# Kernel optimization log

Measured on AMD Instinct MI355X. Metric: run time of the kernel, lower is better.

## Reference

```python
import numpy as np
import jax
import jax.numpy as jnp
from jax import lax

D_MODEL = 1024
BATCH = 8
SEQ = 2048
DEPTH = 2

CTX_LEN = 256
GRID_W = 64
MIX_DIM = D_MODEL
HEAD_DIM = 64
NA_DIM = MIX_DIM // 2
NA_HEADS = NA_DIM // HEAD_DIM
NA_WIN_ROWS = 8
NA_WIN_COLS = 16
POOL_DIM = MIX_DIM // 4
POOL_WINDOWS = (2, 4, 8, 16)
POOL_GROUPS = len(POOL_WINDOWS)
POOL_GROUP_DIM = POOL_DIM // POOL_GROUPS
ML_DIM = MIX_DIM // 4
ML_HEADS = ML_DIM // HEAD_DIM
ML_CHUNK = 64
ML_CONV_W = 5
ML_N_GATES = 4 * ML_HEADS
IN_COLS = 3 * NA_DIM + POOL_DIM + 4 * ML_DIM + ML_N_GATES
PEER_KEYS = 128
PEER_EXPERTS = PEER_KEYS * PEER_KEYS
PEER_HEADS = 8
PEER_TOPK = 16
PEER_DKEY = 256
PEER_BLOCK = 128
ROPE_BASE = 10000.0
EPS = 1e-6


def _rms(x, g):
    xf = x.astype(jnp.float32)
    y = xf * lax.rsqrt(jnp.mean(xf * xf, axis=-1, keepdims=True) + EPS)
    return (y * g.astype(jnp.float32)).astype(x.dtype)


def _heads(u, n_heads):
    return u.reshape(u.shape[:-1] + (n_heads, HEAD_DIM))


def _split_cols(p):
    sizes = (NA_DIM, NA_DIM, NA_DIM, POOL_DIM, ML_DIM, ML_DIM, ML_DIM, ML_DIM, ML_N_GATES)
    offs = np.cumsum(sizes)[:-1].tolist()
    return jnp.split(p, offs, axis=-1)


def _na_latent(q, k, v, k_ctx, v_ctx, rpb):
    B, S, H, d = q.shape
    R = S // GRID_W
    KR = min(NA_WIN_ROWS, R)
    qg = q.reshape(B, R, GRID_W, H, d)
    kg = k.reshape(B, R, GRID_W, H, d)
    vg = v.reshape(B, R, GRID_W, H, d)
    r = jnp.arange(R)
    r0 = jnp.clip(r - KR // 2, 0, R - KR)
    rows = r0[:, None] + jnp.arange(KR)[None, :]
    k_strip = kg[:, rows]
    v_strip = vg[:, rows]
    cq = jnp.arange(GRID_W)
    c0 = jnp.clip(cq - NA_WIN_COLS // 2, 0, GRID_W - NA_WIN_COLS)
    in_win = (cq[None, :] >= c0[:, None]) & (cq[None, :] < c0[:, None] + NA_WIN_COLS)
    br = rows - r[:, None] + (NA_WIN_ROWS - 1)
    bc = jnp.clip(cq[None, :] - cq[:, None] + (NA_WIN_COLS - 1), 0, 2 * NA_WIN_COLS - 2)
    bias = rpb[:, br[:, None, :, None], bc[None, :, None, :]]
    bias = jnp.transpose(bias, (1, 0, 2, 3, 4)).astype(jnp.float32)
    scale = HEAD_DIM ** -0.5
    s_win = jnp.einsum('brwhd,brkxhd->brhwkx', qg, k_strip).astype(jnp.float32) * scale + bias
    s_win = jnp.where(in_win[:, None, :], s_win, -jnp.inf).reshape(B, R, H, GRID_W, KR * GRID_W)
    s_ctx = jnp.einsum('brwhd,bchd->brhwc', qg, k_ctx).astype(jnp.float32) * scale
    p = jax.nn.softmax(jnp.concatenate([s_win, s_ctx], axis=-1), axis=-1).astype(v.dtype)
    p_win = p[..., :KR * GRID_W].reshape(B, R, H, GRID_W, KR, GRID_W)
    p_ctx = p[..., KR * GRID_W:]
    o = jnp.einsum('brhwkx,brkxhd->brwhd', p_win, v_strip) + jnp.einsum('brhwc,bchd->brwhd', p_ctx, v_ctx)
    return o.reshape(B, S, H * d)


def _na_context(q, k, v):
    s = jnp.einsum('bqhd,bkhd->bhqk', q, k).astype(jnp.float32) * HEAD_DIM ** -0.5
    p = jax.nn.softmax(s, axis=-1).astype(v.dtype)
    o = jnp.einsum('bhqk,bkhd->bqhd', p, v)
    return o.reshape(o.shape[:2] + (NA_DIM,))


def _pool_mix(u, pool_w, pool_scale):
    B, T, _ = u.shape
    ug = u.reshape(B, T, POOL_GROUPS, POOL_GROUP_DIM)
    csum = jnp.concatenate([jnp.zeros((B, 1, POOL_GROUPS, POOL_GROUP_DIM), jnp.float32),
                            jnp.cumsum(ug.astype(jnp.float32), axis=1)], axis=1)
    t = jnp.arange(T)
    outs = []
    for gi, w in enumerate(POOL_WINDOWS):
        lo = jnp.clip(t - w // 2, 0, T - 1)
        hi = jnp.clip(t + (w - w // 2 - 1), 0, T - 1)
        total = csum[:, hi + 1, gi] - csum[:, lo, gi]
        cnt = (hi - lo + 1).astype(jnp.float32)[None, :, None]
        outs.append(total / cnt)
    pooled = jnp.stack(outs, axis=2).astype(u.dtype) - ug
    mixed = jnp.einsum('btgc,gcd->btgd', pooled, pool_w)
    return mixed.reshape(B, T, POOL_DIM) * pool_scale


def _dwconv(u, w):
    C = u.shape[-1]
    return lax.conv_general_dilated(u, w[:, None, :].astype(u.dtype), window_strides=(1,), padding='SAME',
                                    dimension_numbers=('NWC', 'WIO', 'NWC'), feature_group_count=C)


def _axial_rope(T):
    t = jnp.arange(T)
    row = (t // GRID_W).astype(jnp.float32)
    col = (t % GRID_W).astype(jnp.float32)
    nf = HEAD_DIM // 4
    inv = ROPE_BASE ** (-jnp.arange(nf, dtype=jnp.float32) / nf)
    ang = jnp.stack([row[:, None] * inv, col[:, None] * inv], axis=1)
    return jnp.cos(ang), jnp.sin(ang)


def _apply_rope(x, cos, sin):
    xs = x.reshape(x.shape[:-1] + (2, 2, HEAD_DIM // 4))
    a, b = xs[..., 0, :], xs[..., 1, :]
    out = jnp.stack([a * cos - b * sin, a * sin + b * cos], axis=-2)
    return out.reshape(x.shape)


def _mlstm_inputs(uq, uk, uv, ug, conv_w, gate_b, rope):
    qk = jax.nn.silu(_dwconv(jnp.concatenate([uq, uk], axis=-1), conv_w))
    q, k = jnp.split(qk, 2, axis=-1)
    to_h = lambda u: jnp.moveaxis(_heads(u, ML_HEADS).astype(jnp.float32), 2, 1)
    q, k, v = to_h(q), to_h(k), to_h(uv)
    if rope is not None:
        q = _apply_rope(q, *rope)
        k = _apply_rope(k, *rope)
    k = k * HEAD_DIM ** -0.5
    g = ug.astype(jnp.float32) + gate_b.astype(jnp.float32)
    g = jnp.moveaxis(g.reshape(g.shape[:2] + (4, ML_HEADS)), (2, 3), (0, 2))
    gates = (g[0], jax.nn.log_sigmoid(g[1]), g[2], jax.nn.log_sigmoid(g[3]))
    return q, k, v, gates


def _mlstm_chunked(q, k, v, log_i, log_f, state):
    B, H, T, d = q.shape
    L = min(ML_CHUNK, T)
    nc = T // L

    def chunks(a):
        return jnp.moveaxis(a.reshape(a.shape[:2] + (nc, L) + a.shape[3:]), 2, 0)

    lower = jnp.tril(jnp.ones((L, L), dtype=bool))

    def step(carry, inp):
        C, n, m = carry
        qc, kc, vc, ic, fc = inp
        b = jnp.cumsum(fc, axis=-1)
        log_d = jnp.where(lower, b[..., :, None] - b[..., None, :] + ic[..., None, :], -jnp.inf)
        inter = b + m[..., None]
        m_t = jnp.maximum(inter, jnp.max(log_d, axis=-1))
        w_intra = jnp.einsum('bhtd,bhsd->bhts', qc, kc) * jnp.exp(log_d - m_t[..., None])
        w_inter = jnp.exp(inter - m_t)
        num = jnp.einsum('bhts,bhsd->bhtd', w_intra, vc) + w_inter[..., None] * jnp.einsum('bhtd,bhde->bhte', qc, C)
        den = jnp.sum(w_intra, axis=-1) + w_inter * jnp.einsum('bhtd,bhd->bht', qc, n)
        h = num / jnp.maximum(jnp.abs(den), jnp.exp(-m_t))[..., None]
        b_last = b[..., -1]
        log_w = b_last[..., None] - b + ic
        m_new = jnp.maximum(b_last + m, jnp.max(log_w, axis=-1))
        w_s = jnp.exp(log_w - m_new[..., None])
        decay = jnp.exp(b_last + m - m_new)
        C_new = decay[..., None, None] * C + jnp.einsum('bhs,bhsd,bhse->bhde', w_s, kc, vc)
        n_new = decay[..., None] * n + jnp.einsum('bhs,bhsd->bhd', w_s, kc)
        return (C_new, n_new, m_new), h

    state, h = lax.scan(step, state, (chunks(q), chunks(k), chunks(v), chunks(log_i), chunks(log_f)))
    return jnp.moveaxis(h, 0, 2).reshape(B, H, T, d), state


def _mlstm_out(h, uo, norm_g):
    hf = h * lax.rsqrt(jnp.mean(h * h, axis=-1, keepdims=True) + EPS)
    hf = jnp.moveaxis(hf, 1, 2).reshape(h.shape[0], h.shape[2], ML_DIM)
    return (hf * norm_g.astype(jnp.float32)).astype(uo.dtype) * jax.nn.sigmoid(uo)


def _token_mix(xn, hn, w_in, ml_gate_b, na_q_g, na_k_g, na_rpb, pool_w, pool_scale, ml_conv, ml_norm_g,
               need_ctx_out):
    lq, lk, lv, lpool, lmq, lmk, lmv, lmo, lmg = _split_cols(xn @ w_in)
    cq, ck, cv, cpool, cmq, cmk, cmv, cmo, cmg = _split_cols(hn @ w_in)
    qn = lambda u: _rms(_heads(u, NA_HEADS), na_q_g)
    kn = lambda u: _rms(_heads(u, NA_HEADS), na_k_g)
    k_ctx, v_ctx = kn(ck), _heads(cv, NA_HEADS)
    na_lat = _na_latent(qn(lq), kn(lk), _heads(lv, NA_HEADS), k_ctx, v_ctx, na_rpb)
    pool_lat = _pool_mix(lpool, pool_w, pool_scale)
    T = xn.shape[1]
    ql, kl, vl, gl = _mlstm_inputs(lmq, lmk, lmv, lmg, ml_conv, ml_gate_b, _axial_rope(T))
    qc, kc, vc, gc = _mlstm_inputs(cmq, cmk, cmv, cmg, ml_conv, ml_gate_b, None)
    B = xn.shape[0]
    zero = (jnp.zeros((B, ML_HEADS, HEAD_DIM, HEAD_DIM), jnp.float32),
            jnp.zeros((B, ML_HEADS, HEAD_DIM), jnp.float32),
            jnp.zeros((B, ML_HEADS), jnp.float32))
    fl = lambda a: jnp.flip(a, axis=2)
    h_cf, st_f = _mlstm_chunked(qc, kc, vc, gc[0], gc[1], zero)
    h_cb, st_b = _mlstm_chunked(fl(qc), fl(kc), fl(vc), fl(gc[2]), fl(gc[3]), zero)
    h_lf, _ = _mlstm_chunked(ql, kl, vl, gl[0], gl[1], st_f)
    h_lb, _ = _mlstm_chunked(fl(ql), fl(kl), fl(vl), fl(gl[2]), fl(gl[3]), st_b)
    ml_lat = _mlstm_out(h_lf + fl(h_lb), lmo, ml_norm_g)
    y_lat = jnp.concatenate([na_lat, pool_lat, ml_lat], axis=-1)
    if not need_ctx_out:
        return y_lat, None
    na_ctx = _na_context(qn(cq), k_ctx, v_ctx)
    pool_ctx = _pool_mix(cpool, pool_w, pool_scale)
    ml_ctx = _mlstm_out(h_cf + fl(h_cb), cmo, ml_norm_g)
    y_ctx = jnp.concatenate([na_ctx, pool_ctx, ml_ctx], axis=-1)
    return y_lat, y_ctx


def _peer(xn, wq, sub_keys, u_tab, v_tab):
    B, T, D = xn.shape
    n = B * T
    tok = xn.reshape(n, D)
    q = (tok @ wq).reshape(n, PEER_HEADS, 2, PEER_DKEY // 2).astype(jnp.float32)
    s = jnp.einsum('nhpd,hpkd->nhpk', q, sub_keys.astype(jnp.float32))
    s1, i1 = lax.top_k(s[:, :, 0], PEER_TOPK)
    s2, i2 = lax.top_k(s[:, :, 1], PEER_TOPK)
    cand_s = (s1[..., :, None] + s2[..., None, :]).reshape(n, PEER_HEADS, PEER_TOPK * PEER_TOPK)
    cand_i = (i1[..., :, None] * PEER_KEYS + i2[..., None, :]).reshape(n, PEER_HEADS, PEER_TOPK * PEER_TOPK)
    top_s, pos = lax.top_k(cand_s, PEER_TOPK)
    idx = jnp.take_along_axis(cand_i, pos, axis=-1)
    gate = jax.nn.softmax(top_s, axis=-1).astype(xn.dtype)
    nb = n // PEER_BLOCK

    def block(args):
        xb, ib, gb = args
        u_e = u_tab[ib]
        v_e = v_tab[ib]
        a = jax.nn.gelu(jnp.einsum('nd,nhkd->nhk', xb, u_e)) * gb
        return jnp.einsum('nhk,nhkd->nd', a, v_e)

    out = lax.map(block, (tok.reshape(nb, PEER_BLOCK, D),
# ... rest of the reference not shown
```

## Files before the change

kernel.hip:

```cpp
#include <hip/hip_runtime.h>
#include <hip/hip_cooperative_groups.h>
#include <cstdio>
namespace cg = cooperative_groups;

#ifndef MEGA
#define MEGA 1
#endif

typedef unsigned short u16;
typedef __attribute__((ext_vector_type(8))) short bf16x8;
typedef __attribute__((ext_vector_type(4))) float f32x4;

#define ML_ROWS 16384
#define MC_ROWS 2048
#define MT_ROWS 18432
#define INC 2832
#define INC_PAD 2944
#define SLOT 4480
#define SMEM_BYTES 69632
#define NPHASES 25

struct P {
  const float *x, *c, *ctx, *c_ctx, *w_ada, *b_ada, *norm1_g, *w_in, *ml_gate_b, *na_q_g, *na_k_g, *na_rpb,
      *pool_w, *pool_scale, *ml_conv, *ml_norm_g, *w_out, *norm2_g, *peer_wq, *peer_keys, *peer_u, *peer_v;
  float* out;
  u16 *WinT, *WoutT, *WsT, *Ub, *Vb;
  float* mod;
  u16* xn;
  u16* U;
  float* MQK;
  u16* Y;
  float* S;
  float* G;
  float* mst;
  float* hc;
  u16* VT;
  u16* VTm;
  signed char* xq;
  float* sx;
  float* su;
  float* slist;
  int* elist;
  float* glist;
  float* hp;
  unsigned* bar;
  long long ph_lo, ph_hi;
};

__device__ __forceinline__ u16 f2bf(float f) {
  unsigned u = __float_as_uint(f);
  u += 0x7fffu + ((u >> 16) & 1u);
  return (u16)(u >> 16);
}
__device__ __forceinline__ float bf2f(u16 h) { return __uint_as_float(((unsigned)h) << 16); }
__device__ __forceinline__ float bflo(unsigned u) { return __uint_as_float(u << 16); }
__device__ __forceinline__ float bfhi(unsigned u) { return __uint_as_float(u & 0xffff0000u); }
__device__ __forceinline__ unsigned pack2(float a, float b) { return (unsigned)f2bf(a) | ((unsigned)f2bf(b) << 16); }
__device__ __forceinline__ unsigned q8pack(float a, float b, float c, float d) {
  int qa = __float2int_rn(a), qb = __float2int_rn(b), qc = __float2int_rn(c), qd = __float2int_rn(d);
  return (unsigned)(qa & 0xff) | ((unsigned)(qb & 0xff) << 8) | ((unsigned)(qc & 0xff) << 16) | ((unsigned)(qd & 0xff) << 24);
}
__device__ __forceinline__ float wave_sum(float v) {
#pragma unroll
  for (int o = 32; o; o >>= 1) v += __shfl_xor(v, o);
  return v;
}
__device__ __forceinline__ void wave_argmax(float& v, int& i) {
#pragma unroll
  for (int o = 32; o; o >>= 1) {
    float ov = __shfl_xor(v, o);
    int oi = __shfl_xor(i, o);
    if (ov > v || (ov == v && oi < i)) { v = ov; i = oi; }
  }
}
__device__ __forceinline__ float sigmoidf_(float x) { return 1.f / (1.f + __expf(-x)); }
__device__ __forceinline__ float siluf_(float x) { return x / (1.f + __expf(-x)); }

#define XB_TMO      128
#define XB_XCNT(j)  (256  + 64 * (j))
#define XB_XSUB(j)  (1280 + 64 * (j))
#define XB_XGEN(j)  (2304 + 64 * (j))
#define XB_TOP      3328
#define XB_TOPGEN   3392
#define XCD_BAR_WORDS 3456
#define XB_SPIN_CAP (1u << 18)
#define LAS __attribute__((address_space(3)))
__device__ __forceinline__ unsigned xb_ld(unsigned* p)              { return __hip_atomic_load(p, __ATOMIC_RELAXED, __HIP_MEMORY_SCOPE_AGENT); }
__device__ __forceinline__ unsigned xb_add(unsigned* p, unsigned v) { return __hip_atomic_fetch_add(p, v, __ATOMIC_RELAXED, __HIP_MEMORY_SCOPE_AGENT); }
__device__ __forceinline__ unsigned xb_xcc_id() { return (unsigned)__builtin_amdgcn_s_getreg((3 << 11) | 20) & 0xFu; }
#define XB_SPIN(cond, bar) do { unsigned _sp = 0; while (cond) { __builtin_amdgcn_s_sleep(1); \
    if ((++_sp & 255u) == 0u) { if (xb_ld(&(bar)[XB_TMO])) break; if (_sp > XB_SPIN_CAP) { atomicAdd(&(bar)[XB_TMO], 1u); break; } } } } while (0)
struct XcdBarrier { unsigned* bar; unsigned x; volatile LAS unsigned* st; };
__device__ __forceinline__ XcdBarrier xcd_barrier_post(unsigned* bar, volatile LAS unsigned* st) {
    XcdBarrier b; b.bar = bar; b.x = xb_xcc_id(); b.st = st;
    if (threadIdx.x == 0) (void)xb_add(&bar[XB_XCNT(b.x)], 1u);
    return b;
}
__device__ __forceinline__ void xcd_barrier_complete(unsigned* bar, unsigned x, unsigned& nloc, unsigned& nx) {
    const unsigned G = gridDim.x * gridDim.y * gridDim.z;
    unsigned sum, cnt, mine, sp = 0u;
    for (;;) {
        sum = 0u; cnt = 0u; mine = 0u;
#pragma unroll
        for (unsigned j = 0; j < 16; ++j) { const unsigned c = xb_ld(&bar[XB_XCNT(j)]); sum += c; cnt += (c > 0u) ? 1u : 0u; mine = (j == x) ? c : mine; }
        if (sum == G) break;
        __builtin_amdgcn_s_sleep(1);
        if ((++sp & 255u) == 0u) { if (xb_ld(&bar[XB_TMO])) break; if (sp > XB_SPIN_CAP) { atomicAdd(&bar[XB_TMO], 1u); break; } }
    }
    nloc = mine > 0u ? mine : 1u; nx = cnt > 0u ? cnt : 1u;
}
__device__ __forceinline__ void xcd_barrier(const XcdBarrier& b) {
    asm volatile("s_waitcnt vmcnt(0)" ::: "memory");
    __syncthreads();
    if (threadIdx.x == 0) {
        unsigned* bar = b.bar;
        __builtin_amdgcn_s_waitcnt(0);
        unsigned nloc = b.st[0], nx = b.st[1];
        if (nloc == 0u) { xcd_barrier_complete(bar, b.x, nloc, nx); b.st[0] = nloc; b.st[1] = nx; }
        const unsigned old = xb_add(&bar[XB_XSUB(b.x)], 1u);
        const unsigned gen = old / nloc;
        if (old + 1u == (gen + 1u) * nloc) {
            __builtin_amdgcn_fence(__ATOMIC_RELEASE, "agent");
            asm volatile("s_waitcnt vmcnt(0)" ::: "memory");
            const unsigned og = xb_add(&bar[XB_TOP], 1u);
            const unsigned tg = og / nx;
            if (og + 1u == (tg + 1u) * nx) xb_add(&bar[XB_TOPGEN], 1u);
            else XB_SPIN(xb_ld(&bar[XB_TOPGEN]) == tg, bar);
            __builtin_amdgcn_fence(__ATOMIC_ACQUIRE, "agent");
            xb_add(&bar[XB_XGEN(b.x)], 1u);
            asm volatile("s_waitcnt vmcnt(0)" ::: "memory");
        } else {
            XB_SPIN(xb_ld(&bar[XB_XGEN(b.x)]) == gen, bar);
            __builtin_amdgcn_fence(__ATOMIC_ACQUIRE, "agent");
            asm volatile("s_waitcnt vmcnt(0)" ::: "memory");
        }
    }
    __syncthreads();
}

__device__ __forceinline__ void transpose_item(const float* __restrict__ src, int N, u16* __restrict__ dst, int kt, int nt, float* tl) {
  const int tid = threadIdx.x;
#pragma unroll 4
  for (int i = 0; i < 16; i++) {
    int idx = tid + 256 * i;
    int kk = idx >> 6, nn = idx & 63;
    int n = nt * 64 + nn;
    float v = (n < N) ? src[(size_t)(kt * 64 + kk) * N + n] : 0.f;
    tl[kk * 65 + nn] = v;
  }
  __syncthreads();
#pragma unroll 4
  for (int i = 0; i < 16; i++) {
    int idx = tid + 256 * i;
    int nn = idx >> 6, kk = idx & 63;
    dst[(size_t)(nt * 64 + nn) * 1024 + kt * 64 + kk] = f2bf(tl[kk * 65 + nn]);
  }
  __syncthreads();
}

__device__ __forceinline__ void wst_item(const P& p, int it, float* sm) {
  const int tid = threadIdx.x;
  int l = it >> 8, hp = (it >> 4) & 15, dt = it & 15;
  float* As = sm;
  float* Ks = sm + 64 * 33;
  const float* wq = p.peer_wq + (size_t)l * 1024 * 2048;
  const float* keys = p.peer_keys + ((size_t)l * 16 + hp) * 128 * 128;
  int d = tid & 63, cg_ = tid >> 6;
  float acc[32];
#pragma unroll
  for (int c = 0; c < 32; c++) acc[c] = 0.f;
  for (int jc = 0; jc < 4; jc++) {
    __syncthreads();
#pragma unroll
    for (int i = 0; i < 8; i++) {
      int idx = tid + 256 * i;
      int dd = idx >> 5, j = idx & 31;
      As[dd * 33 + j] = wq[(size_t)(dt * 64 + dd) * 2048 + hp * 128 + jc * 32 + j];
    }
#pragma unroll
    for (int i = 0; i < 16; i++) {
      int idx = tid + 256 * i;
      int k = idx >> 5, j = idx & 31;
      Ks[k * 33 + j] = keys[k * 128 + jc * 32 + j];
    }
    __syncthreads();
    for (int j = 0; j < 32; j++) {
      float a = As[d * 33 + j];
#pragma unroll
      for (int c = 0; c < 32; c++) acc[c] += a * Ks[(cg_ * 32 + c) * 33 + j];
    }
  }
  u16* dst = p.WsT + (size_t)l * 2048 * 1024;
#pragma unroll
  for (int c = 0; c < 32; c++) dst[(size_t)(hp * 128 + cg_ * 32 + c) * 1024 + dt * 64 + d] = f2bf(acc[c]);
  __syncthreads();
}

__device__ __forceinline__ void mod_item(const P& p, int it, float* sm) {
  const int tid = threadIdx.x;
  int l = it / 96, cc = it % 96;
  float* sc = sm;
  float* red = sm + 9216;
  for (int idx = tid; idx < 9216; idx += 256) {
    int r = idx >> 10, k = idx & 1023;
    float v = (r < 8) ? p.c[r * 1024 + k] : p.c_ctx[k];
    sc[idx] = siluf_(v);
  }
  __syncthreads();
  int cl = tid & 63, kg = tid >> 6;
  int col = cc * 64 + cl;
  float acc[9];
#pragma unroll
  for (int r = 0; r < 9; r++) acc[r] = 0.f;
  const float* wa = p.w_ada + (size_t)l * 1024 * 6144;
#pragma unroll 16
  for (int k = kg * 256; k < kg * 256 + 256; k++) {
    float w = wa[(size_t)k * 6144 + col];
#pragma unroll
    for (int r = 0; r < 9; r++) acc[r] += sc[r * 1024 + k] * w;
  }
#pragma unroll
  for (int r = 0; r < 9; r++) red[(kg * 9 + r) * 64 + cl] = acc[r];
  __syncthreads();
  if (kg == 0) {
    float bb = p.b_ada[l * 6144 + col];
#pragma unroll
    for (int r = 0; r < 9; r++) {
      float s = red[(0 * 9 + r) * 64 + cl] + red[(1 * 9 + r) * 64 + cl] + red[(2 * 9 + r) * 64 + cl] + red[(3 * 9 + r) * 64 + cl];
      p.mod[(size_t)(l * 9 + r) * 6144 + col] = s + bb;
    }
  }
  __syncthreads();
}

__device__ __forceinline__ void phase_prologue(const P& p, char* smem) {
  float* sm = (float*)smem;
  const int tid = threadIdx.x;
  const int N_A = 2 * 16 * 46, N_B = 2 * 16 * 16, N_C = 512, N_D = 192, N_E = 4096;
  const int total = N_A + N_B + N_C + N_D + N_E;
  for (int item = blockIdx.x; item < total; item += gridDim.x) {
    int it = item;
    if (it < N_D) { mod_item(p, it, sm); continue; }
    it -= N_D;
    if (it < N_C) { wst_item(p, it, sm); continue; }
    it -= N_C;
    if (it < N_A) {
      int l = it / (16 * 46), r = it % (16 * 46);
      transpose_item(p.w_in + (size_t)l * 1024 * INC, INC, p.WinT + (size_t)l * INC_PAD * 1024, r / 46, r % 46, sm);
      continue;
    }
    it -= N_A;
    if (it < N_B) {
      int l = it >> 8, r = it & 255;
      transpose_item(p.w_out + (size_t)l * 1024 * 1024, 1024, p.WoutT + (size_t)l * 1024 * 1024, r >> 4, r & 15, sm);
      continue;
    }
    it -= N_B;
    {
      if ((it >> 11) == 0) {
        const int lane_ = tid & 63, w_ = tid >> 6;
        const int chunk_ = it & 2047;
#pragma unroll
        for (int rr = 0; rr < 4; rr++) {
          const int R = chunk_ * 16 + w_ * 4 + rr;
          const float4* src = (const float4*)(p.peer_u + (size_t)R * 1024 + lane_ * 16);
          float4 v0 = src[0], v1 = src[1], v2 = src[2], v3 = src[3];
          float mx = fmaxf(fmaxf(fmaxf(fabsf(v0.x), fabsf(v0.y)), fmaxf(fabsf(v0.z), fabsf(v0.w))), fmaxf(fmaxf(fabsf(v1.x), fabsf(v1.y)), fmaxf(fabsf(v1.z), fabsf(v1.w))));
          mx = fmaxf(mx, fmaxf(fmaxf(fmaxf(fabsf(v2.x), fabsf(v2.y)), fmaxf(fabsf(v2.z), fabsf(v2.w))), fmaxf(fmaxf(fabsf(v3.x), fabsf(v3.y)), fmaxf(fabsf(v3.z), fabsf(v3.w)))));
#pragma unroll
          for (int o = 32; o; o >>= 1) mx = fmaxf(mx, __shfl_xor(mx, o));
          const float inv = mx > 0.f ? 127.f / mx : 0.f;
          uint4 o;
          o.x = q8pack(v0.x * inv, v0.y * inv, v0.z * inv, v0.w * inv);
          o.y = q8pack(v1.x * inv, v1.y * inv, v1.z * inv, v1.w * inv);
          o.z = q8pack(v2.x * inv, v2.y * inv, v2.z * inv, v2.w * inv);
          o.w = q8pack(v3.x * inv, v3.y * inv, v3.z * inv, v3.w * inv);
          const unsigned ll = (unsigned)R >> 14, ee = (unsigned)R & 16383u;
          size_t off = ((size_t)((ll * 8u + (unsigned)(lane_ >> 3)) * 16384u + ee)) * 128 + (lane_ & 7) * 16;
          *(uint4*)((unsigned char*)p.Ub + off) = o;
          if (lane_ == 0) p.su[R] = mx * (1.f / 127.f);
        }
        continue;
      }
      int tab = it >> 11;
      int chunk = it & 2047;
      const float scl = tab ? 8.f : 64.f;
      const float4* src = (const float4*)(tab ? p.peer_v : p.peer_u) + (size_t)chunk * 4096;
      unsigned char* dstb = (unsigned char*)(tab ? p.Vb : p.Ub);
#pragma unroll
      for (int i = 0; i < 4; i++) {
        int q = i * 256 + tid;
        float4 v0 = src[q * 4 + 0], v1 = src[q * 4 + 1], v2 = src[q * 4 + 2], v3 = src[q * 4 + 3];
        uint4 o;
        int w_;
        w_ = __builtin_amdgcn_cvt_pk_fp8_f32(v0.x * scl, v0.y * scl, 0, false);
        w_ = __builtin_amdgcn_cvt_pk_fp8_f32(v0.z * scl, v0.w * scl, w_, true);
        o.x = (unsigned)w_;
        w_ = __builtin_amdgcn_cvt_pk_fp8_f32(v1.x * scl, v1.y * scl, 0, false);
        w_ = __builtin_amdgcn_cvt_pk_fp8_f32(v1.z * scl, v1.w * scl, w_, true);
        o.y = (unsigned)w_;
        w_ = __builtin_amdgcn_cvt_pk_fp8_f32(v2.x * scl, v2.y * scl, 0, false);
        w_ = __builtin_amdgcn_cvt_pk_fp8_f32(v2.z * scl, v2.w * scl, w_, true);
        o.z = (unsigned)w_;
        w_ = __builtin_amdgcn_cvt_pk_fp8_f32(v3.x * scl, v3.y * scl, 0, false);
        w_ = __builtin_amdgcn_cvt_pk_fp8_f32(v3.z * scl, v3.w * scl, w_, true);
        o.w = (unsigned)w_;
        {
          unsigned G = (unsigned)chunk * 1024u + (unsigned)q;
          unsigned ll = G >> 20, ee = (G >> 6) & 16383u, cgp = G & 63u;
          size_t off = ((size_t)((ll * 8u + (cgp >> 3)) * 16384u + ee)) * 128 + (cgp & 7u) * 16;
          *(uint4*)(dstb + off) = o;
        }
      }
    }
  }
}

__device__ __forceinline__ void phase_norm(const P& p, int l, int which) {
  const int tid = threadIdx.x, lane = tid & 63, w = tid >> 6;
  const int nrows = (which == 2 && l == 1) ? ML_ROWS : MT_ROWS;
  const float* g = (which == 1 ? p.norm1_g : p.norm2_g) + l * 1024;
  for (int item = blockIdx.x; item * 4 < nrows; item += gridDim.x) {
    int row = item * 4 + w;
// ... 503 lines not shown
  for (int item = blockIdx.x; item < total; item += gridDim.x) {
    if (item < N_MLB) mlB_item(p, item);
    else attn_item(p, l, ATT_SPLIT + item - N_MLB, (float*)smem);
  }
}

__device__ __forceinline__ void mlB_item(const P& p, int item) {
  const int tid = threadIdx.x;
  int seq = item / 17, ech = item - seq * 17;
  int el = ech * 256 + tid;
  if (el >= 4160) return;
  float* base = p.mst + (size_t)(seq * 36) * SLOT;
  float loc[36], bl[36], ml[36];
#pragma unroll
  for (int j = 0; j < 36; j++) {
    loc[j] = base[(size_t)j * SLOT + el];
    bl[j] = base[(size_t)j * SLOT + 4160];
    ml[j] = base[(size_t)j * SLOT + 4161];
  }
  float m = 0.f, val = 0.f;
#pragma unroll
  for (int j = 0; j < 36; j++) {
    base[(size_t)j * SLOT + el] = val;
    if (el == 0) base[(size_t)j * SLOT + 4162] = m;
    float mn = fmaxf(bl[j] + m, ml[j]);
    val = __expf(bl[j] + m - mn) * val + __expf(ml[j] - mn) * loc[j];
    m = mn;
  }
}

__device__ __forceinline__ bf16x8 pack8(float4 a, float4 b) {
  union { bf16x8 v; unsigned u[4]; } r;
  r.u[0] = pack2(a.x, a.y); r.u[1] = pack2(a.z, a.w); r.u[2] = pack2(b.x, b.y); r.u[3] = pack2(b.z, b.w);
  return r.v;
}
__device__ __forceinline__ void phase_mlC(const P& p, int l, char* smem) {
  const int tid = threadIdx.x, lane = tid & 63, w = tid >> 6, q = lane & 15, quad = lane >> 4;
  const u16* mqk = (const u16*)p.MQK;
  const int nch = (l == 0) ? 36 : 32;
  const int total = 32 * nch;
  const int mrow = (q >> 2) * 8 + (q & 3);
  for (int item = blockIdx.x; item < total; item += gridDim.x) {
    int bh = item / nch, c = item % nch + (l == 0 ? 0 : 4);
    int b = bh >> 2, h = bh & 3;
    const int rowbase = (c < 4) ? (ML_ROWS + b * 256 + c * 64) : (b * 2048 + (c - 4) * 64);
    const int tau_t = w * 16 + q;
    const int trow = rowbase + tau_t;
    const bf16x8 bq0 = *(const bf16x8*)(mqk + (size_t)trow * 512 + h * 64 + quad * 8);
    const bf16x8 bq1 = *(const bf16x8*)(mqk + (size_t)trow * 512 + h * 64 + 32 + quad * 8);
    const u16* vt = (c < 4) ? (p.VTm + VTM_CTX_OFF + (size_t)((b * 4 + h) * 64 + q) * 256 + c * 64 + quad * 8)
                            : (p.VTm + (size_t)((b * 4 + h) * 64 + q) * 2048 + (c - 4) * 64 + quad * 8);
    const size_t vstr = (c < 4) ? (size_t)16 * 256 : (size_t)16 * 2048;
    f32x4 hs[4];
#pragma unroll
    for (int et = 0; et < 4; et++) hs[et] = (f32x4){0.f, 0.f, 0.f, 0.f};
#pragma unroll 1
    for (int dir = 0; dir < 2; dir++) {
      int j = dir ? (c < 4 ? 3 - c : 4 + 31 - (c - 4)) : c;
      const float* slot = p.mst + (size_t)(((b * 4 + h) * 2 + dir) * 36 + j) * SLOT;
      const int pt = dir ? 63 - tau_t : tau_t;
      const float m0 = slot[4162];
      const float bt = slot[4224 + pt];
      const float mt = bt + fmaxf(m0, slot[4352 + pt]);
      const float winter = __expf(bt + m0 - mt);
      f32x4 aw[4], ac[4];
#pragma unroll
      for (int et = 0; et < 4; et++) { aw[et] = (f32x4){0.f, 0.f, 0.f, 0.f}; ac[et] = (f32x4){0.f, 0.f, 0.f, 0.f}; }
      float dsum = 0.f;
#pragma unroll
      for (int kb = 0; kb < 2; kb++) {
        float wv[8];
#pragma unroll
        for (int T = 0; T < 2; T++) {
          const u16* kp = mqk + (size_t)(rowbase + kb * 32 + mrow + T * 4) * 512 + 256 + h * 64 + quad * 8;
          bf16x8 a0 = *(const bf16x8*)kp;
          bf16x8 a1 = *(const bf16x8*)(kp + 32);
          f32x4 sacc = (f32x4){0.f, 0.f, 0.f, 0.f};
          sacc = __builtin_amdgcn_mfma_f32_16x16x32_bf16(a0, bq0, sacc, 0, 0, 0);
          sacc = __builtin_amdgcn_mfma_f32_16x16x32_bf16(a1, bq1, sacc, 0, 0, 0);
#pragma unroll
          for (int rr = 0; rr < 4; rr++) {
            int tau_s = kb * 32 + quad * 8 + T * 4 + rr;
            int ps = dir ? 63 - tau_s : tau_s;
            bool valid = dir ? (tau_s >= tau_t) : (tau_s <= tau_t);
            float cs = slot[4288 + ps];
            float v = valid ? sacc[rr] * __expf(bt - mt + cs) : 0.f;
            wv[T * 4 + rr] = v;
            dsum += v;
          }
        }
        union { bf16x8 v; unsigned u[4]; } pk;
        pk.u[0] = pack2(wv[0], wv[1]); pk.u[1] = pack2(wv[2], wv[3]); pk.u[2] = pack2(wv[4], wv[5]); pk.u[3] = pack2(wv[6], wv[7]);
#pragma unroll
        for (int et = 0; et < 4; et++) {
          bf16x8 av = *(const bf16x8*)(vt + et * vstr + kb * 32);
          aw[et] = __builtin_amdgcn_mfma_f32_16x16x32_bf16(av, pk.v, aw[et], 0, 0, 0);
        }
      }
#pragma unroll
      for (int et = 0; et < 4; et++) {
        const float* cp = slot + (et * 16 + q) * 64 + quad * 8;
        bf16x8 c0 = pack8(*(const float4*)cp, *(const float4*)(cp + 4));
        bf16x8 c1 = pack8(*(const float4*)(cp + 32), *(const float4*)(cp + 36));
        ac[et] = __builtin_amdgcn_mfma_f32_16x16x32_bf16(c0, bq0, ac[et], 0, 0, 0);
        ac[et] = __builtin_amdgcn_mfma_f32_16x16x32_bf16(c1, bq1, ac[et], 0, 0, 0);
      }
      float qn = 0.f;
      {
        const float* np_ = slot + 4096 + quad * 8;
        float4 n0 = *(const float4*)np_, n1 = *(const float4*)(np_ + 4), n2 = *(const float4*)(np_ + 32), n3 = *(const float4*)(np_ + 36);
        union { bf16x8 v; unsigned u[4]; } q0, q1;
        q0.v = bq0; q1.v = bq1;
        qn += bflo(q0.u[0]) * n0.x + bfhi(q0.u[0]) * n0.y + bflo(q0.u[1]) * n0.z + bfhi(q0.u[1]) * n0.w;
        qn += bflo(q0.u[2]) * n1.x + bfhi(q0.u[2]) * n1.y + bflo(q0.u[3]) * n1.z + bfhi(q0.u[3]) * n1.w;
        qn += bflo(q1.u[0]) * n2.x + bfhi(q1.u[0]) * n2.y + bflo(q1.u[1]) * n2.z + bfhi(q1.u[1]) * n2.w;
        qn += bflo(q1.u[2]) * n3.x + bfhi(q1.u[2]) * n3.y + bflo(q1.u[3]) * n3.z + bfhi(q1.u[3]) * n3.w;
      }
      qn += __shfl_xor(qn, 16);
      qn += __shfl_xor(qn, 32);
      dsum += __shfl_xor(dsum, 16);
      dsum += __shfl_xor(dsum, 32);
      float den = dsum + winter * qn;
      float ih = 1.f / fmaxf(fabsf(den), __expf(-mt));
#pragma unroll
      for (int et = 0; et < 4; et++)
#pragma unroll
        for (int rr = 0; rr < 4; rr++) hs[et][rr] += (aw[et][rr] + winter * ac[et][rr]) * ih;
    }
    float ss = 0.f;
#pragma unroll
    for (int et = 0; et < 4; et++)
#pragma unroll
      for (int rr = 0; rr < 4; rr++) ss += hs[et][rr] * hs[et][rr];
    ss += __shfl_xor(ss, 16);
    ss += __shfl_xor(ss, 32);
    float rs = rsqrtf(ss * (1.f / 64.f) + 1e-6f);
#pragma unroll
    for (int et = 0; et < 4; et++) {
      int e0 = h * 64 + et * 16 + quad * 4;
      uint2 uo = *(const uint2*)(p.U + (size_t)trow * INC + 2560 + e0);
      float4 ng = *(const float4*)(p.ml_norm_g + l * 256 + e0);
      float o0 = hs[et][0] * rs * ng.x * sigmoidf_(bflo(uo.x));
      float o1 = hs[et][1] * rs * ng.y * sigmoidf_(bfhi(uo.x));
      float o2 = hs[et][2] * rs * ng.z * sigmoidf_(bflo(uo.y));
      float o3 = hs[et][3] * rs * ng.w * sigmoidf_(bfhi(uo.y));
      uint2 ov;
      ov.x = pack2(o0, o1);
      ov.y = pack2(o2, o3);
      *(uint2*)(p.Y + (size_t)trow * 1024 + 768 + e0) = ov;
    }
  }
}

typedef __attribute__((ext_vector_type(2))) float f32x2;
__device__ __forceinline__ float gelu_tanh(float x) {
  float u = 0.7978845608028654f * (x + 0.044715f * x * x * x);
  float th = 1.f - 2.f / (1.f + __expf(2.f * u));
  return 0.5f * x * (1.f + th);
}
__device__ __forceinline__ float dot16_fp8(const f32x2* xr, uint4 v) {
  f32x2 s = __builtin_amdgcn_cvt_pk_f32_fp8((int)v.x, false) * xr[0];
  s += __builtin_amdgcn_cvt_pk_f32_fp8((int)v.x, true) * xr[1];
  s += __builtin_amdgcn_cvt_pk_f32_fp8((int)v.y, false) * xr[2];
  s += __builtin_amdgcn_cvt_pk_f32_fp8((int)v.y, true) * xr[3];
  s += __builtin_amdgcn_cvt_pk_f32_fp8((int)v.z, false) * xr[4];
  s += __builtin_amdgcn_cvt_pk_f32_fp8((int)v.z, true) * xr[5];
  s += __builtin_amdgcn_cvt_pk_f32_fp8((int)v.w, false) * xr[6];
  s += __builtin_amdgcn_cvt_pk_f32_fp8((int)v.w, true) * xr[7];
  return s.x + s.y;
}
__device__ __forceinline__ void axpy16_fp8(f32x2* acc, float a, uint4 v) {
  f32x2 av = (f32x2){a, a};
  acc[0] += av * __builtin_amdgcn_cvt_pk_f32_fp8((int)v.x, false);
  acc[1] += av * __builtin_amdgcn_cvt_pk_f32_fp8((int)v.x, true);
  acc[2] += av * __builtin_amdgcn_cvt_pk_f32_fp8((int)v.y, false);
  acc[3] += av * __builtin_amdgcn_cvt_pk_f32_fp8((int)v.y, true);
  acc[4] += av * __builtin_amdgcn_cvt_pk_f32_fp8((int)v.z, false);
  acc[5] += av * __builtin_amdgcn_cvt_pk_f32_fp8((int)v.z, true);
  acc[6] += av * __builtin_amdgcn_cvt_pk_f32_fp8((int)v.w, false);
  acc[7] += av * __builtin_amdgcn_cvt_pk_f32_fp8((int)v.w, true);
}

__device__ __forceinline__ unsigned fkey(float f) {
  unsigned u = __float_as_uint(f);
  return (u & 0x80000000u) ? ~u : (u | 0x80000000u);
}
__device__ __forceinline__ int mbcnt64(unsigned long long m) {
  return __builtin_amdgcn_mbcnt_hi((unsigned)(m >> 32), __builtin_amdgcn_mbcnt_lo((unsigned)m, 0));
}
#define WAVE_LDS_FENCE() do { __builtin_amdgcn_fence(__ATOMIC_RELEASE, "wavefront"); __builtin_amdgcn_wave_barrier(); __builtin_amdgcn_fence(__ATOMIC_ACQUIRE, "wavefront"); } while (0)

#define RADIX_BODY(COUNT)                                                                  \
  unsigned pf = 0;                                                                         \
  int bit = 31;                                                                            \
  bool done = false;                                                                       \
  {                                                                                        \
    unsigned c = 0xC1000000u;                                                \
    int n = COUNT;                                                                         \
    n = __builtin_amdgcn_readfirstlane(n);                                                 \
    if (n < 16) {                                                                          \
      _Pragma("unroll 1") for (c = 0xC0800000u; c >= 0xBE800000u; c -= 0x00800000u) {      \
        n = COUNT;                                                                         \
        n = __builtin_amdgcn_readfirstlane(n);                                             \
        if (n >= 16) { pf = c; bit = 22; done = (n == 16); break; }                        \
      }                                                                                    \
    }                                                                                      \
  }                                                                                        \
  if (!done) {                                                                             \
    _Pragma("unroll 1") for (; bit >= 0; --bit) {                                          \
      const unsigned c = pf | (1u << bit);                                                 \
      int n = COUNT;                                                                       \
      n = __builtin_amdgcn_readfirstlane(n);                                               \
      if (n >= 16) { pf = c; if (n == 16) break; }                                         \
    }                                                                                      \
  }                                                                                        \
  return (unsigned)__builtin_amdgcn_readfirstlane((int)pf);
__device__ __forceinline__ unsigned radix_thr2(unsigned k0, unsigned k1) {
  RADIX_BODY((__popcll(__ballot(k0 >= c)) + __popcll(__ballot(k1 >= c))))
}
__device__ __forceinline__ unsigned radix_thr4(unsigned k0, unsigned k1, unsigned k2, unsigned k3) {
  RADIX_BODY((__popcll(__ballot(k0 >= c)) + __popcll(__ballot(k1 >= c)) + __popcll(__ballot(k2 >= c)) + __popcll(__ballot(k3 >= c))))
}
__device__ __forceinline__ void phase_peer_topk(const P& p, int l, char* smem) {
  const int tid = threadIdx.x, lane = tid & 63, w = tid >> 6;
  float* wl = (float*)smem + w * 512;
  float* cs = wl;
  int* ci = (int*)(wl + 32);
  int* el = (int*)(wl + 64);
  float* sl = wl + 192;
  const int nrows = (l == 1) ? ML_ROWS : MT_ROWS;
  const int nw = gridDim.x * 4;
  for (int row = blockIdx.x * 4 + w; row < nrows; row += nw) {
    float na0, na1, nb0, nb1;
    {
      const float* sp0 = p.S + (size_t)row * 2048;
      na0 = sp0[lane]; na1 = sp0[64 + lane]; nb0 = sp0[128 + lane]; nb1 = sp0[192 + lane];
    }
#pragma unroll 1
    for (int h = 0; h < 8; h++) {
      float a0 = na0, a1 = na1, b0 = nb0, b1 = nb1;
      {
        const float* spn = p.S + (size_t)row * 2048 + ((h + 1) & 7) * 256;
        na0 = spn[lane]; na1 = spn[64 + lane]; nb0 = spn[128 + lane]; nb1 = spn[192 + lane];
      }
      unsigned kA0 = fkey(a0), kA1 = fkey(a1), kB0 = fkey(b0), kB1 = fkey(b1);
      const unsigned pA = radix_thr2(kA0, kA1), pB = radix_thr2(kB0, kB1);
      {
        unsigned long long m0 = __ballot(kA0 >= pA), m1 = __ballot(kA1 >= pA);
        int p0 = mbcnt64(m0), p1 = __popcll(m0) + mbcnt64(m1);
        if (kA0 >= pA && p0 < 16) { cs[p0] = a0; ci[p0] = lane; }
        if (kA1 >= pA && p1 < 16) { cs[p1] = a1; ci[p1] = lane + 64; }
        m0 = __ballot(kB0 >= pB); m1 = __ballot(kB1 >= pB);
        p0 = mbcnt64(m0); p1 = __popcll(m0) + mbcnt64(m1);
        if (kB0 >= pB && p0 < 16) { cs[16 + p0] = b0; ci[16 + p0] = lane; }
        if (kB1 >= pB && p1 < 16) { cs[16 + p1] = b1; ci[16 + p1] = lane + 64; }
      }
      WAVE_LDS_FENCE();
      const int ii = lane >> 2, jb = (lane & 3) * 4;
      float s1 = cs[ii];
      float c0 = s1 + cs[16 + jb + 0], c1 = s1 + cs[16 + jb + 1], c2 = s1 + cs[16 + jb + 2], c3 = s1 + cs[16 + jb + 3];
      int e1 = ci[ii] * 128;
      int f0 = e1 + ci[16 + jb + 0], f1 = e1 + ci[16 + jb + 1], f2 = e1 + ci[16 + jb + 2], f3 = e1 + ci[16 + jb + 3];
      unsigned k0 = fkey(c0), k1 = fkey(c1), k2 = fkey(c2), k3 = fkey(c3);
      const unsigned pC = radix_thr4(k0, k1, k2, k3);
      {
        unsigned long long m0 = __ballot(k0 >= pC), m1 = __ballot(k1 >= pC), m2 = __ballot(k2 >= pC), m3 = __ballot(k3 >= pC);
        int q0 = mbcnt64(m0);
        int q1 = __popcll(m0) + mbcnt64(m1);
        int q2 = __popcll(m0) + __popcll(m1) + mbcnt64(m2);
        int q3 = __popcll(m0) + __popcll(m1) + __popcll(m2) + mbcnt64(m3);
        if (k0 >= pC && q0 < 16) { el[h * 16 + q0] = f0; sl[h * 16 + q0] = c0; }
        if (k1 >= pC && q1 < 16) { el[h * 16 + q1] = f1; sl[h * 16 + q1] = c1; }
        if (k2 >= pC && q2 < 16) { el[h * 16 + q2] = f2; sl[h * 16 + q2] = c2; }
        if (k3 >= pC && q3 < 16) { el[h * 16 + q3] = f3; sl[h * 16 + q3] = c3; }
      }
      WAVE_LDS_FENCE();
    }
    {
      float v0 = sl[lane], v1 = sl[64 + lane];
      float m0 = v0, m1 = v1;
#pragma unroll
      for (int o = 1; o < 16; o <<= 1) { m0 = fmaxf(m0, __shfl_xor(m0, o)); m1 = fmaxf(m1, __shfl_xor(m1, o)); }
      float e0 = __expf(v0 - m0), e1 = __expf(v1 - m1);
      float s0 = e0, s1 = e1;
#pragma unroll
      for (int o = 1; o < 16; o <<= 1) { s0 += __shfl_xor(s0, o); s1 += __shfl_xor(s1, o); }
      sl[lane] = e0 / s0;
      sl[64 + lane] = e1 / s1;
    }
    WAVE_LDS_FENCE();
    p.elist[(size_t)row * 128 + lane] = el[lane];
    p.elist[(size_t)row * 128 + 64 + lane] = el[64 + lane];
    p.glist[(size_t)row * 128 + lane] = sl[lane];
    p.glist[(size_t)row * 128 + 64 + lane] = sl[64 + lane];
    p.slist[(size_t)row * 128 + lane] = p.su[l * 16384 + el[lane]];
    p.slist[(size_t)row * 128 + 64 + lane] = p.su[l * 16384 + el[64 + lane]];
    WAVE_LDS_FENCE();
  }
}

struct PeerMeta {
  int id0, id1;
  uint4 xq;
  float h0[8], h1[8], g0, g1, s0, s1;
};
template <int PH>
__device__ __forceinline__ void peer_load_meta(const P& p, int t, int k, int lane, PeerMeta& m) {
  m.id0 = p.elist[(size_t)t * 128 + lane];
  m.id1 = p.elist[(size_t)t * 128 + 64 + lane];
  if (PH == 0) {
    m.xq = *(const uint4*)(p.xq + (size_t)t * 1024 + k * 128 + (lane & 7) * 16);
  } else {
#pragma unroll
    for (int kk = 0; kk < 8; kk++) {
      m.h0[kk] = p.hp[((size_t)t * 8 + kk) * 128 + lane];
      m.h1[kk] = p.hp[((size_t)t * 8 + kk) * 128 + 64 + lane];
    }
    m.g0 = p.glist[(size_t)t * 128 + lane];
    m.g1 = p.glist[(size_t)t * 128 + 64 + lane];
    const float sxt = p.sx[t];
    m.s0 = p.slist[(size_t)t * 128 + lane] * sxt;
    m.s1 = p.slist[(size_t)t * 128 + 64 + lane] * sxt;
  }
}
template <int PH>
__device__ __forceinline__ void peer_issue(const PeerMeta& m, int* idb, float* alb, const unsigned char* tab, int lane, uint4* rr, uint4& xq) {
  idb[lane] = m.id0;
  idb[64 + lane] = m.id1;
  if (PH == 0) {
    xq = m.xq;
  } else {
    float h0 = ((m.h0[0] + m.h0[1]) + (m.h0[2] + m.h0[3])) + ((m.h0[4] + m.h0[5]) + (m.h0[6] + m.h0[7]));
    float h1 = ((m.h1[0] + m.h1[1]) + (m.h1[2] + m.h1[3])) + ((m.h1[4] + m.h1[5]) + (m.h1[6] + m.h1[7]));
    alb[lane] = gelu_tanh(h0 * m.s0) * m.g0;
    alb[64 + lane] = gelu_tanh(h1 * m.s1) * m.g1;
  }
  WAVE_LDS_FENCE();
  const int es = lane >> 3;
#pragma unroll
  for (int i = 0; i < 16; i++) rr[i] = *(const uint4*)(tab + (size_t)idb[i * 8 + es] * 128);
}
template <int PH>
__device__ __forceinline__ void peer_compute(const P& p, int l, int t, bool valid, int k, int lane, const uint4* rr, const uint4& xq4, const float* alb) {
  const int es = lane >> 3;
  const int s0 = (PH == 0) ? 1 : 8, s1 = (PH == 0) ? 2 : 16, s2 = (PH == 0) ? 4 : 32;
  const bool c0 = (lane & s0) != 0, c1 = (lane & s1) != 0, c2 = (lane & s2) != 0;
  const int B = (c0 ? 8 : 0) + (c1 ? 4 : 0) + (c2 ? 2 : 0);
  float v[16];
  if (PH == 0) {
#pragma unroll
    for (int i = 0; i < 16; i++) {
      int a_ = __builtin_amdgcn_sdot4((int)rr[i].x, (int)xq4.x, 0, false);
      a_ = __builtin_amdgcn_sdot4((int)rr[i].y, (int)xq4.y, a_, false);
      a_ = __builtin_amdgcn_sdot4((int)rr[i].z, (int)xq4.z, a_, false);
      a_ = __builtin_amdgcn_sdot4((int)rr[i].w, (int)xq4.w, a_, false);
      v[i] = (float)a_;
    }
  } else {
    f32x2 acc[8];
#pragma unroll
    for (int i = 0; i < 8; i++) acc[i] = (f32x2){0.f, 0.f};
#pragma unroll
    for (int i = 0; i < 16; i++) axpy16_fp8(acc, alb[i * 8 + es], rr[i]);
#pragma unroll
    for (int i = 0; i < 8; i++) { v[2 * i] = acc[i].x; v[2 * i + 1] = acc[i].y; }
  }
  float k8[8], k4[4], k2[2];
#pragma unroll
  for (int i = 0; i < 8; i++) k8[i] = (c0 ? v[i + 8] : v[i]) + __shfl_xor(c0 ? v[i] : v[i + 8], s0);
#pragma unroll
  for (int i = 0; i < 4; i++) k4[i] = (c1 ? k8[i + 4] : k8[i]) + __shfl_xor(c1 ? k8[i] : k8[i + 4], s1);
#pragma unroll
  for (int i = 0; i < 2; i++) k2[i] = (c2 ? k4[i + 2] : k4[i]) + __shfl_xor(c2 ? k4[i] : k4[i + 2], s2);
  if (PH == 0) {
    float* hq = p.hp + ((size_t)t * 8 + k) * 128;
    if (valid) {
      hq[(B + 0) * 8 + es] = k2[0];
      hq[(B + 1) * 8 + es] = k2[1];
    }
  } else {
    const int col = k * 128 + (lane & 7) * 16 + B;
    const int mr = t < ML_ROWS ? (t >> 11) : 8;
    const float2 g2 = *(const float2*)(p.mod + (size_t)(l * 9 + mr) * 6144 + 5120 + col);
    float2* dst = (float2*)(t < ML_ROWS ? p.out + (size_t)t * 1024 + col : p.hc + (size_t)(t - ML_ROWS) * 1024 + col);
    float2 cur = *dst;
    cur.x += g2.x * 0.125f * k2[0];
    cur.y += g2.y * 0.125f * k2[1];
    if (valid) *dst = cur;
  }
}
template <int PH>
__device__ __forceinline__ void phase_peer_uv(const P& p, int l, char* smem) {
  const int tid = threadIdx.x, lane = tid & 63, w = tid >> 6;
  int* idA = (int*)smem + w * 512;
  int* idB = idA + 128;
  float* alA = (float*)(idA + 256);
  float* alB = alA + 128;
  const int nrows = (l == 1) ? ML_ROWS : MT_ROWS;
  const int k = blockIdx.x & 7;
  const int gw = (blockIdx.x >> 3) * 4 + w, ngw = (gridDim.x >> 3) * 4;
  const unsigned char* tab = (const unsigned char*)(PH == 0 ? p.Ub : p.Vb) + (size_t)((l * 8 + k) * 16384) * 128 + (lane & 7) * 16;
  PeerMeta M;
  uint4 rrA[16], rrB[16];
  uint4 xqA = make_uint4(0, 0, 0, 0), xqB = xqA;
  if (gw >= nrows) return;
  const int nit = (nrows - gw + ngw - 1) / ngw;
  const int tlast = gw + (nit - 1) * ngw;
  peer_load_meta<PH>(p, gw, k, lane, M);
  peer_issue<PH>(M, idA, alA, tab, lane, rrA, xqA);
  peer_load_meta<PH>(p, min(gw + ngw, tlast), k, lane, M);
#pragma unroll 1
  for (int i = 0; i < nit; i += 2) {
    const int tA = gw + i * ngw, tB = tA + ngw;
    peer_issue<PH>(M, idB, alB, tab, lane, rrB, xqB);
    peer_load_meta<PH>(p, min(tB + ngw, tlast), k, lane, M);
    peer_compute<PH>(p, l, tA, true, k, lane, rrA, xqA, alA);
    peer_issue<PH>(M, idA, alA, tab, lane, rrA, xqA);
    peer_load_meta<PH>(p, min(tB + 2 * ngw, tlast), k, lane, M);
    peer_compute<PH>(p, l, min(tB, tlast), tB <= tlast, k, lane, rrB, xqB, alB);
  }
}

#define RUN(k, call)                         \
  if (lo <= (k) && (k) < hi) {               \
    call;                                    \
    if ((k) + 1 < hi) xcd_barrier(xb);       \
  }
#define LAYER(l, base)                                                                                                    \
  RUN(base + 0, phase_norm(p, l, 1))                                                                                     \
  RUN(base + 1, phase_gemm<0>(p, l, p.xn, p.WinT + (size_t)l * INC_PAD * 1024, MT_ROWS / 128, INC_PAD / 128, smem))     \
  RUN(base + 2, phase_mixprep(p, l, smem))                                                                               \
  RUN(base + 3, phase_attn_mlA(p, l, smem))                                                                              \
  RUN(base + 4, phase_attn_mlB(p, l, smem))                                                                                            \
  RUN(base + 5, phase_mlC(p, l, smem))                                                                                   \
  RUN(base + 6, phase_gemm<1>(p, l, p.Y, p.WoutT + (size_t)l * 1024 * 1024, (l == 0 ? MT_ROWS : ML_ROWS) / 128, 8, smem)) \
  RUN(base + 7, phase_norm(p, l, 2))                                                                                     \
  RUN(base + 8, phase_gemm<2>(p, l, p.xn, p.WsT + (size_t)l * 2048 * 1024, (l == 0 ? MT_ROWS : ML_ROWS) / 128, 16, smem)) \
  RUN(base + 9, phase_peer_topk(p, l, smem))                                                                             \
  RUN(base + 10, phase_peer_uv<0>(p, l, smem))                                                                            \
  RUN(base + 11, phase_peer_uv<1>(p, l, smem))

__global__ void __launch_bounds__(256, 2) fwd_kernel(P p) {
  __shared__ __attribute__((aligned(16))) char smem[SMEM_BYTES];
  __shared__ uint4 xb_words;
  cg::grid_group grid = cg::this_grid();
  const int lo = (int)p.ph_lo, hi = (int)p.ph_hi;
  if (threadIdx.x == 0) xb_words = make_uint4(0u, 0u, 0u, 0u);
  __syncthreads();
  XcdBarrier xb = xcd_barrier_post(p.bar, (volatile LAS unsigned*)&xb_words);
  if (hi - lo > 1) grid.sync();
  RUN(0, phase_prologue(p, smem))
  LAYER(0, 1)
  LAYER(1, 13)
}

extern "C" void kernel_launch(void* const* d_in, const int* in_sizes, int n_in, void* d_out, int out_size, void* d_ws,
                              size_t ws_size, hipStream_t stream) {
  static int grid_blocks = 0;
  if (!grid_blocks) {
    int dev = 0, cus = 0, per_cu = 0;
    hipGetDevice(&dev);
    hipDeviceGetAttribute(&cus, hipDeviceAttributeMultiprocessorCount, dev);
    hipOccupancyMaxActiveBlocksPerMultiprocessor(&per_cu, fwd_kernel, 256, 0);
    if (per_cu < 1) per_cu = 1;
    if (per_cu > 2) per_cu = 2;
    grid_blocks = (cus * per_cu) & ~7;
  }
  P p{};
  const float** ins = (const float**)&p;
  for (int i = 0; i < 22; i++) ins[i] = (const float*)d_in[i];
  p.out = (float*)d_out;
  char* ws = (char*)d_ws;
  size_t off = 0;
  auto take = [&](size_t bytes) { char* r = ws + off; off += (bytes + 255) & ~(size_t)255; return r; };
  p.WinT = (u16*)take((size_t)2 * INC_PAD * 1024 * 2);
  p.WoutT = (u16*)take((size_t)2 * 1024 * 1024 * 2);
  p.WsT = (u16*)take((size_t)2 * 2048 * 1024 * 2);
  p.Ub = (u16*)take((size_t)2 * 16384 * 1024);
  p.Vb = (u16*)take((size_t)2 * 16384 * 1024);
  p.xq = (signed char*)take((size_t)MT_ROWS * 1024);
  p.sx = (float*)take((size_t)MT_ROWS * 4);
  p.su = (float*)take((size_t)2 * 16384 * 4);
  p.slist = (float*)take((size_t)MT_ROWS * 128 * 4);
  p.elist = (int*)take((size_t)MT_ROWS * 128 * 4);
  p.glist = (float*)take((size_t)MT_ROWS * 128 * 4);
  p.mod = (float*)take((size_t)2 * 9 * 6144 * 4);
  p.xn = (u16*)take((size_t)MT_ROWS * 1024 * 2);
  p.U = (u16*)take((size_t)MT_ROWS * INC * 2);
  p.MQK = (float*)take((size_t)MT_ROWS * 512 * 2);
  p.Y = (u16*)take((size_t)MT_ROWS * 1024 * 2);
  p.S = (float*)p.U;
  p.hp = (float*)take((size_t)MT_ROWS * 8 * 128 * 4);
  p.G = (float*)take((size_t)MT_ROWS * 16 * 4);
  p.mst = (float*)take((size_t)2304 * SLOT * 4);
  p.hc = (float*)take((size_t)MC_ROWS * 1024 * 4);
  p.bar = (unsigned*)take((size_t)XCD_BAR_WORDS * 4);
  p.VTm = (u16*)take((size_t)(8 * 4 * 64) * (2048 + 256) * 2);
  p.VT = (u16*)take((size_t)(8 * 8 * 64) * (2048 + 256) * 2);
  if (off > ws_size) { fprintf(stderr, "workspace too small: need %zu have %zu\n", off, ws_size); return; }
  (void)hipMemsetAsync(p.bar, 0, (size_t)XCD_BAR_WORDS * 4, stream);
#if MEGA
  p.ph_lo = 0; p.ph_hi = NPHASES;
  void* args[] = {&p};
  hipError_t e = hipLaunchCooperativeKernel((void*)fwd_kernel, dim3(grid_blocks), dim3(256), args, 0, stream);
  if (e != hipSuccess) fprintf(stderr, "cooperative launch failed: %s (grid %d)\n", hipGetErrorString(e), grid_blocks);
#else
  for (int ph = 0; ph < NPHASES; ph++) {
    p.ph_lo = ph; p.ph_hi = ph + 1;
    void* args[] = {&p};
    hipError_t e = hipLaunchCooperativeKernel((void*)fwd_kernel, dim3(grid_blocks), dim3(256), args, 0, stream);
    if (e != hipSuccess) fprintf(stderr, "cooperative launch failed: %s (grid %d)\n", hipGetErrorString(e), grid_blocks);
  }
#endif
}
```

Measured before the change: 3.213 ms.

## Split PEER activation into separate phase and prefetch residual row for V pass

```diff
diff --git a/kernel.hip b/kernel.hip
--- a/kernel.hip
+++ b/kernel.hip
@@ -18,7 +18,7 @@
 #define INC_PAD 2944
 #define SLOT 4480
 #define SMEM_BYTES 69632
-#define NPHASES 25
+#define NPHASES 27
 
 struct P {
   const float *x, *c, *ctx, *c_ctx, *w_ada, *b_ada, *norm1_g, *w_in, *ml_gate_b, *na_q_g, *na_k_g, *na_rpb,
@@ -1128,38 +1128,38 @@
 struct PeerMeta {
   int id0, id1;
   uint4 xq;
-  float h0[8], h1[8], g0, g1, s0, s1;
+  float g0, g1;
+  float2 cur, g2;
 };
 template <int PH>
-__device__ __forceinline__ void peer_load_meta(const P& p, int t, int k, int lane, PeerMeta& m) {
+__device__ __forceinline__ void peer_load_meta(const P& p, int l, int t, int k, int lane, PeerMeta& m) {
   m.id0 = p.elist[(size_t)t * 128 + lane];
   m.id1 = p.elist[(size_t)t * 128 + 64 + lane];
   if (PH == 0) {
     m.xq = *(const uint4*)(p.xq + (size_t)t * 1024 + k * 128 + (lane & 7) * 16);
   } else {
-#pragma unroll
-    for (int kk = 0; kk < 8; kk++) {
-      m.h0[kk] = p.hp[((size_t)t * 8 + kk) * 128 + lane];
-      m.h1[kk] = p.hp[((size_t)t * 8 + kk) * 128 + 64 + lane];
-    }
     m.g0 = p.glist[(size_t)t * 128 + lane];
     m.g1 = p.glist[(size_t)t * 128 + 64 + lane];
-    const float sxt = p.sx[t];
-    m.s0 = p.slist[(size_t)t * 128 + lane] * sxt;
-    m.s1 = p.slist[(size_t)t * 128 + 64 + lane] * sxt;
+    {
+      const int Bc = ((lane & 8) ? 8 : 0) + ((lane & 16) ? 4 : 0) + ((lane & 32) ? 2 : 0);
+      const int col = k * 128 + (lane & 7) * 16 + Bc;
+      const int mr = t < ML_ROWS ? (t >> 11) : 8;
+      m.g2 = *(const float2*)(p.mod + (size_t)(l * 9 + mr) * 6144 + 5120 + col);
+      m.cur = *(const float2*)(t < ML_ROWS ? p.out + (size_t)t * 1024 + col : p.hc + (size_t)(t - ML_ROWS) * 1024 + col);
+    }
   }
 }
 template <int PH>
-__device__ __forceinline__ void peer_issue(const PeerMeta& m, int* idb, float* alb, const unsigned char* tab, int lane, uint4* rr, uint4& xq) {
+__device__ __forceinline__ void peer_issue(const PeerMeta& m, int* idb, float* alb, const unsigned char* tab, int lane, uint4* rr, uint4& xq, float2& rmw, float2& gsc) {
   idb[lane] = m.id0;
   idb[64 + lane] = m.id1;
   if (PH == 0) {
     xq = m.xq;
   } else {
-    float h0 = ((m.h0[0] + m.h0[1]) + (m.h0[2] + m.h0[3])) + ((m.h0[4] + m.h0[5]) + (m.h0[6] + m.h0[7]));
-    float h1 = ((m.h1[0] + m.h1[1]) + (m.h1[2] + m.h1[3])) + ((m.h1[4] + m.h1[5]) + (m.h1[6] + m.h1[7]));
-    alb[lane] = gelu_tanh(h0 * m.s0) * m.g0;
-    alb[64 + lane] = gelu_tanh(h1 * m.s1) * m.g1;
+    alb[lane] = m.g0;
+    alb[64 + lane] = m.g1;
+    rmw = m.cur;
+    gsc = m.g2;
   }
   WAVE_LDS_FENCE();
   const int es = lane >> 3;
@@ -1167,7 +1167,7 @@
   for (int i = 0; i < 16; i++) rr[i] = *(const uint4*)(tab + (size_t)idb[i * 8 + es] * 128);
 }
 template <int PH>
-__device__ __forceinline__ void peer_compute(const P& p, int l, int t, bool valid, int k, int lane, const uint4* rr, const uint4& xq4, const float* alb) {
+__device__ __forceinline__ void peer_compute(const P& p, int l, int t, bool valid, int k, int lane, const uint4* rr, const uint4& xq4, const float* alb, float2 rmw, float2 gsc) {
   const int es = lane >> 3;
   const int s0 = (PH == 0) ? 1 : 8, s1 = (PH == 0) ? 2 : 16, s2 = (PH == 0) ? 4 : 32;
   const bool c0 = (lane & s0) != 0, c1 = (lane & s1) != 0, c2 = (lane & s2) != 0;
@@ -1206,12 +1206,10 @@
     }
   } else {
     const int col = k * 128 + (lane & 7) * 16 + B;
-    const int mr = t < ML_ROWS ? (t >> 11) : 8;
-    const float2 g2 = *(const float2*)(p.mod + (size_t)(l * 9 + mr) * 6144 + 5120 + col);
     float2* dst = (float2*)(t < ML_ROWS ? p.out + (size_t)t * 1024 + col : p.hc + (size_t)(t - ML_ROWS) * 1024 + col);
-    float2 cur = *dst;
-    cur.x += g2.x * 0.125f * k2[0];
-    cur.y += g2.y * 0.125f * k2[1];
+    float2 cur = rmw;
+    cur.x += gsc.x * 0.125f * k2[0];
+    cur.y += gsc.y * 0.125f * k2[1];
     if (valid) *dst = cur;
   }
 }
@@ -1229,21 +1227,41 @@
   PeerMeta M;
   uint4 rrA[16], rrB[16];
   uint4 xqA = make_uint4(0, 0, 0, 0), xqB = xqA;
+  float2 rmA = make_float2(0.f, 0.f), rmB = rmA, gsA = rmA, gsB = rmA;
   if (gw >= nrows) return;
   const int nit = (nrows - gw + ngw - 1) / ngw;
   const int tlast = gw + (nit - 1) * ngw;
-  peer_load_meta<PH>(p, gw, k, lane, M);
-  peer_issue<PH>(M, idA, alA, tab, lane, rrA, xqA);
-  peer_load_meta<PH>(p, min(gw + ngw, tlast), k, lane, M);
+  peer_load_meta<PH>(p, l, gw, k, lane, M);
+  peer_issue<PH>(M, idA, alA, tab, lane, rrA, xqA, rmA, gsA);
+  peer_load_meta<PH>(p, l, min(gw + ngw, tlast), k, lane, M);
 #pragma unroll 1
   for (int i = 0; i < nit; i += 2) {
     const int tA = gw + i * ngw, tB = tA + ngw;
-    peer_issue<PH>(M, idB, alB, tab, lane, rrB, xqB);
-    peer_load_meta<PH>(p, min(tB + ngw, tlast), k, lane, M);
-    peer_compute<PH>(p, l, tA, true, k, lane, rrA, xqA, alA);
-    peer_issue<PH>(M, idA, alA, tab, lane, rrA, xqA);
-    peer_load_meta<PH>(p, min(tB + 2 * ngw, tlast), k, lane, M);
-    peer_compute<PH>(p, l, min(tB, tlast), tB <= tlast, k, lane, rrB, xqB, alB);
+    peer_issue<PH>(M, idB, alB, tab, lane, rrB, xqB, rmB, gsB);
+    peer_load_meta<PH>(p, l, min(tB + ngw, tlast), k, lane, M);
+    peer_compute<PH>(p, l, tA, true, k, lane, rrA, xqA, alA, rmA, gsA);
+    peer_issue<PH>(M, idA, alA, tab, lane, rrA, xqA, rmA, gsA);
+    peer_load_meta<PH>(p, l, min(tB + 2 * ngw, tlast), k, lane, M);
+    peer_compute<PH>(p, l, min(tB, tlast), tB <= tlast, k, lane, rrB, xqB, alB, rmB, gsB);
+  }
+}
+
+__device__ __forceinline__ void phase_peer_act(const P& p, int l) {
+  const int tid = threadIdx.x, lane = tid & 63, w = tid >> 6;
+  const int nrows = (l == 1) ? ML_ROWS : MT_ROWS;
+  const int nw = gridDim.x * 4;
+  for (int t = blockIdx.x * 4 + w; t < nrows; t += nw) {
+    float h0 = 0.f, h1 = 0.f;
+#pragma unroll
+    for (int kk = 0; kk < 8; kk++) {
+      h0 += p.hp[((size_t)t * 8 + kk) * 128 + lane];
+      h1 += p.hp[((size_t)t * 8 + kk) * 128 + 64 + lane];
+    }
+    const float sxt = p.sx[t];
+    const float s0 = p.slist[(size_t)t * 128 + lane] * sxt, s1 = p.slist[(size_t)t * 128 + 64 + lane] * sxt;
+    const float g0 = p.glist[(size_t)t * 128 + lane], g1 = p.glist[(size_t)t * 128 + 64 + lane];
+    p.glist[(size_t)t * 128 + lane] = gelu_tanh(h0 * s0) * g0;
+    p.glist[(size_t)t * 128 + 64 + lane] = gelu_tanh(h1 * s1) * g1;
   }
 }
 
@@ -1264,7 +1282,8 @@
   RUN(base + 8, phase_gemm<2>(p, l, p.xn, p.WsT + (size_t)l * 2048 * 1024, (l == 0 ? MT_ROWS : ML_ROWS) / 128, 16, smem)) \
   RUN(base + 9, phase_peer_topk(p, l, smem))                                                                             \
   RUN(base + 10, phase_peer_uv<0>(p, l, smem))                                                                            \
-  RUN(base + 11, phase_peer_uv<1>(p, l, smem))
+  RUN(base + 11, phase_peer_act(p, l))                                                                                   \
+  RUN(base + 12, phase_peer_uv<1>(p, l, smem))
 
 __global__ void __launch_bounds__(256, 2) fwd_kernel(P p) {
   __shared__ __attribute__((aligned(16))) char smem[SMEM_BYTES];
@@ -1277,7 +1296,7 @@
   if (hi - lo > 1) grid.sync();
   RUN(0, phase_prologue(p, smem))
   LAYER(0, 1)
-  LAYER(1, 13)
+  LAYER(1, 14)
 }
 
 extern "C" void kernel_launch(void* const* d_in, const int* in_sizes, int n_in, void* d_out, int out_size, void* d_ws,
```

Measured after the change: 3.160 ms. About the same (-1.6%).
